# Kernel optimization log

Measured on AMD Instinct MI355X. Metric: run time of the kernel, lower is better.

Reference implementation:

```python
import jax, jax.numpy as jnp
from jax import lax
import numpy as np


D_MODEL = 1024
BATCH = 8
SEQ = 8192
DEPTH = 1
DEC_BATCH = 8
DEC_SEQ = 2048

GRID_W = 64
PLE_DIM = 256
POOL_WIDTH = 1024
POOL_GROUPS = 4
POOL_GROUP_WIDTH = POOL_WIDTH // POOL_GROUPS
POOL_WINDOWS = (2, 4, 8, 16)
N_Q_HEADS = 16
N_KV_HEADS = 4
HEADS_PER_KV = N_Q_HEADS // N_KV_HEADS
HEAD_DIM = 64
Q_WIDTH = N_Q_HEADS * HEAD_DIM
KV_WIDTH = N_KV_HEADS * HEAD_DIM
ROPE_AXIS_DIM = HEAD_DIM // 2
ROPE_BASE = 10000.0
Q_BLOCK = 128
EPS = 1e-6
IN_SPLITS = (POOL_WIDTH, POOL_WIDTH, Q_WIDTH, KV_WIDTH, KV_WIDTH, Q_WIDTH, D_MODEL, D_MODEL)
IN_WIDTH = sum(IN_SPLITS)
SPLIT_POINTS = tuple(int(v) for v in np.cumsum(IN_SPLITS)[:-1])


def rms_norm(x, g):
    xf = x.astype(jnp.float32)
    y = xf * lax.rsqrt(jnp.mean(xf * xf, axis=-1, keepdims=True) + EPS)
    return (y * g.astype(jnp.float32)).astype(x.dtype)


def rope_1d(x, pos):
    dim = x.shape[-1]
    freqs = ROPE_BASE ** (-jnp.arange(0, dim, 2, dtype=jnp.float32) / dim)
    ang = pos[:, None] * freqs[None, :]
    cos = jnp.cos(ang)[None, :, None, :]
    sin = jnp.sin(ang)[None, :, None, :]
    xf = x.astype(jnp.float32)
    x1, x2 = xf[..., : dim // 2], xf[..., dim // 2:]
    out = jnp.concatenate([x1 * cos - x2 * sin, x2 * cos + x1 * sin], axis=-1)
    return out.astype(x.dtype)


def axial_rope(x, pos_row, pos_col):
    return jnp.concatenate([rope_1d(x[..., :ROPE_AXIS_DIM], pos_row),
                            rope_1d(x[..., ROPE_AXIS_DIM:], pos_col)], axis=-1)


def pool_mixer(u, pool_w, pool_scale):
    B, T, _ = u.shape
    uf = u.astype(jnp.float32)
    c = jnp.concatenate([jnp.zeros((B, 1, POOL_WIDTH), jnp.float32), jnp.cumsum(uf, axis=1)], axis=1)
    t = jnp.arange(T)
    groups = []
    for gi, w in enumerate(POOL_WINDOWS):
        sl = slice(gi * POOL_GROUP_WIDTH, (gi + 1) * POOL_GROUP_WIDTH)
        lo = jnp.clip(t - w // 2, 0, T)
        hi = jnp.clip(t + w - w // 2, 0, T)
        cnt = (hi - lo).astype(jnp.float32)
        cg = c[:, :, sl]
        mean = (cg[:, hi] - cg[:, lo]) / cnt[None, :, None]
        groups.append(mean - uf[..., sl])
    pooled = jnp.stack(groups, axis=2).astype(u.dtype)
    mixed = jnp.einsum('btgc,gcd->btgd', pooled, pool_w).reshape(B, T, POOL_WIDTH)
    return mixed * pool_scale


def block_attention(q, k, v):
    B, T, _, _ = q.shape
    n_blk = T // Q_BLOCK
    scale = HEAD_DIM ** -0.5
    qb = q.reshape(B, n_blk, Q_BLOCK, N_KV_HEADS, HEADS_PER_KV, HEAD_DIM)
    qb = jnp.moveaxis(qb, 1, 0)

    def one_block(qi):
        s = jnp.einsum('bqkgd,bskd->bkgqs', qi, k, preferred_element_type=jnp.float32) * scale
        p = jax.nn.softmax(s, axis=-1)
        return jnp.einsum('bkgqs,bskd->bqkgd', p.astype(v.dtype), v)

    o = lax.map(one_block, qb)
    return jnp.moveaxis(o, 0, 1).reshape(B, T, Q_WIDTH)


def encoder_layer(x, p_i, norm_pre, w_in, pool_w, pool_scale, w_branch_a, q_norm, k_norm,
                  w_branch_b, w_out, norm_post, ple_norm, w_ple_gate, w_ple_in):
    B, T, _ = x.shape
    rows = T // GRID_W
    pos_row = jnp.repeat(jnp.arange(rows, dtype=jnp.float32), GRID_W)
    pos_col = jnp.tile(jnp.arange(GRID_W, dtype=jnp.float32), rows)

    h = rms_norm(x, norm_pre)
    u = h @ w_in
    ua, za, q, k, v, zb, ma, mb = jnp.split(u, SPLIT_POINTS, axis=-1)

    a = pool_mixer(ua, pool_w, pool_scale) * jax.nn.silu(za)
    a = a @ w_branch_a

    q = rms_norm(q.reshape(B, T, N_Q_HEADS, HEAD_DIM), q_norm)
    k = rms_norm(k.reshape(B, T, N_KV_HEADS, HEAD_DIM), k_norm)
    v = v.reshape(B, T, N_KV_HEADS, HEAD_DIM)
    q = axial_rope(q, pos_row, pos_col)
    k = axial_rope(k, pos_row, pos_col)
    b = block_attention(q, k, v) * jax.nn.silu(zb)
    b = b @ w_branch_b

    merged = jax.nn.sigmoid(ma) * a + jax.nn.sigmoid(mb) * b
    x = x + rms_norm(merged @ w_out, norm_post)

    gate = jax.nn.sigmoid(rms_norm(x, ple_norm) @ w_ple_gate)
    return x + gate * (p_i @ w_ple_in)


def trunk(x, p, norm_pre, w_in, pool_w, pool_scale, w_branch_a, q_norm, k_norm,
          w_branch_b, w_out, norm_post, ple_norm, w_ple_gate, w_ple_in):
    for i in range(DEPTH):
        x = encoder_layer(x, p[i], norm_pre[i], w_in[i], pool_w[i], pool_scale[i], w_branch_a[i],
                          q_norm[i], k_norm[i], w_branch_b[i], w_out[i], norm_post[i],
                          ple_norm[i], w_ple_gate[i], w_ple_in[i])
    return x


def setup_inputs(seed: int = 0) -> dict:
    key = jax.random.key(seed)
    ks = jax.random.split(key, 20)
    f32 = jnp.float32

    def nrm(k, shape, scale=1.0):
        return jax.random.normal(k, shape, f32) * scale

    return {
        'x_prompt': nrm(ks[0], (BATCH, SEQ, D_MODEL)),
        'x_sample': nrm(ks[1], (DEC_BATCH, DEC_SEQ, D_MODEL)),
        'p_prompt': nrm(ks[2], (DEPTH, BATCH, SEQ, PLE_DIM)),
        'p_sample': nrm(ks[3], (DEPTH, DEC_BATCH, DEC_SEQ, PLE_DIM)),
        'norm_pre': 1.0 + nrm(ks[4], (DEPTH, D_MODEL), 0.05),
        'w_in': nrm(ks[5], (DEPTH, D_MODEL, IN_WIDTH), D_MODEL ** -0.5),
        'pool_w': nrm(ks[6], (DEPTH, POOL_GROUPS, POOL_GROUP_WIDTH, POOL_GROUP_WIDTH), POOL_GROUP_WIDTH ** -0.5),
        'pool_scale': 1.0 + nrm(ks[7], (DEPTH, POOL_WIDTH), 0.05),
        'w_branch_a': nrm(ks[8], (DEPTH, POOL_WIDTH, D_MODEL), POOL_WIDTH ** -0.5),
        'q_norm': 1.0 + nrm(ks[9], (DEPTH, HEAD_DIM), 0.05),
        'k_norm': 1.0 + nrm(ks[10], (DEPTH, HEAD_DIM), 0.05),
        'w_branch_b': nrm(ks[11], (DEPTH, Q_WIDTH, D_MODEL), Q_WIDTH ** -0.5),
        'w_out': nrm(ks[12], (DEPTH, D_MODEL, D_MODEL), D_MODEL ** -0.5),
        'norm_post': 1.0 + nrm(ks[13], (DEPTH, D_MODEL), 0.05),
        'ple_norm': 1.0 + nrm(ks[14], (DEPTH, D_MODEL), 0.05),
        'w_ple_gate': nrm(ks[15], (DEPTH, D_MODEL, D_MODEL), D_MODEL ** -0.5),
        'w_ple_in': nrm(ks[16], (DEPTH, PLE_DIM, D_MODEL), PLE_DIM ** -0.5),
    }


def reference(x_prompt, x_sample, p_prompt, p_sample, norm_pre, w_in, pool_w, pool_scale, w_branch_a,
              q_norm, k_norm, w_branch_b, w_out, norm_post, ple_norm, w_ple_gate, w_ple_in):
    y_prompt = trunk(x_prompt, p_prompt, norm_pre, w_in, pool_w, pool_scale, w_branch_a, q_norm, k_norm,
                     w_branch_b, w_out, norm_post, ple_norm, w_ple_gate, w_ple_in)
    y_sample = trunk(x_sample, p_sample, norm_pre, w_in, pool_w, pool_scale, w_branch_a, q_norm, k_norm,
                     w_branch_b, w_out, norm_post, ple_norm, w_ple_gate, w_ple_in)
    return (y_prompt, y_sample)
```

## Files before the change

kernel.hip:

```cpp
#include <hip/hip_runtime.h>
#include <hip/hip_cooperative_groups.h>
#include <hip/hip_bf16.h>
#include <cstdio>
#include <cstdint>
#include <cmath>
namespace cg = cooperative_groups;

namespace pg8 {
#define PG8_LAS __attribute__((address_space(3)))
typedef unsigned short bf16_t;
typedef short bf16x8 __attribute__((ext_vector_type(8)));
typedef float f32x4 __attribute__((ext_vector_type(4)));
typedef unsigned u32x4 __attribute__((ext_vector_type(4)));
constexpr int BM = 256, BK = 64, HALF = 128, HTB = HALF * BK * 2  , STAGE_BYTES = 8 * HTB, NXCD = 8, WGM = 8;

__host__ __device__ __forceinline__ int lds_byte(int r, int c) { const int st = (r >> 4) * 2 + (c >> 5), rr = r & 15, cc = c & 31, ob = rr * 64 + cc * 2; return st * 1024 + (ob ^ (((ob >> 9) & 1) << 5)); }
__host__ __device__ __forceinline__ void stage_rc(int b, int& R, int& C) { const int st = b / 1024, sb = b % 1024, swz = sb ^ (((sb >> 9) & 1) << 5); R = (st >> 1) * 16 + swz / 64; C = (st & 1) * 32 + (swz % 64) / 2; }
__host__ __device__ __forceinline__ int perm32(int rho) { const int n = rho >> 4, i = rho & 15; return 8 * (i >> 2) + 4 * n + (i & 3); }

struct Unit { int pm, pn; };
struct Gemm { const bf16_t* A; const bf16_t* A2; const bf16_t* Bt; int lda, ldb, K, K1; size_t a_pn_off; };

struct StaticOrder {
    int nM, nN, nwg, G, c;
// ... 331 lines not shown
template<int THRL> __device__ __forceinline__ void attn_unit(long qrow0,long kvrow0,int NT,int h,const bf16*Q,const bf16*__restrict__ K,const bf16*__restrict__ V,bf16*O,const bf16*__restrict__ Gt,char*shm){
  const int tid=threadIdx.x,lane=tid&63,r32=lane&31,hi=lane>>5; const int wid=__builtin_amdgcn_readfirstlane(tid>>6);
  const bf16*Qw=Q+(qrow0+wid*QBLK)*QP+h*D;
  const bf16*Kh=K+kvrow0*KP+(h>>2)*D,*Vh=V+kvrow0*KP+(h>>2)*D;
  const unsigned lds0=(unsigned)(uintptr_t)shm;
  float*wsf=(float*)(shm+LDS_WS)+wid*64;
  const bf16*ksrc=Kh+(long)lane*KP+wid*8;
  const bf16*vsrc=Vh+(long)(16*(wid&3)+(lane>>2))*KP+(wid>>2)*32+(lane&3)*8;
  const unsigned kdst=lds0+LDS_K+wid*1024, vdst=lds0+LDS_V+wid*1024;
  #define DMA_K(t,slot) glds16(ksrc+(long)(t)*KVBLK*KP,(unsigned)__builtin_amdgcn_readfirstlane(kdst+(slot)))
  #define DMA_V(t,slot) glds16(vsrc+(long)(t)*KVBLK*KP,(unsigned)__builtin_amdgcn_readfirstlane(vdst+(slot)))
  const int vb0=(int)(lds0+LDS_V)+((lane>>4)&1)*32+(lane&3)*8+(4*hi+((lane&15)>>2))*64;
  const char*Kbase=shm+LDS_K; bf16x8 kf[8];
  const lds_cptr shm3=(lds_cptr)shm; const lds_cptr kp0=shm3+LDS_K+hi*1024+r32*16; const lds_cptr vp0=shm3+LDS_V+((lane>>4)&1)*32+(lane&3)*8+(4*hi+((lane&15)>>2))*64;
  DMA_K(0,0);DMA_V(0,0);DMA_K(1,SLOTB);
  bf16x8 qr[4];
  #pragma unroll
  for(int d0=0;d0<4;++d0)qr[d0]=*reinterpret_cast<const bf16x8*>(&Qw[(long)r32*QP+d0*16+hi*8]);
  float mhat=0.f,l_reg=0.f;f32x16 o[2];o[0]=f32x16{};o[1]=f32x16{};f32x16 negm=f32x16{};asm volatile("":"+v"(negm));
  #define CMASK(P0,P1,t) do{}while(0)
  bool resc=false;
  #define START(P0,P1) do{ const float rm=rowmax(P0,P1); resc=false; \
    { const float dl=rm; mhat=fadd_s(mhat,dl); \
      _Pragma("unroll") for(int r=0;r<16;++r){P0[r]=fsub_s(P0[r],dl);P1[r]=fsub_s(P1[r],dl);} \
      _Pragma("unroll") for(int r=0;r<16;++r)negm[r]=-mhat; asm volatile("":"+v"(negm)); } \
    _Pragma("unroll") for(int r=0;r<16;++r)P0[r]=__builtin_amdgcn_exp2f(P0[r]); }while(0)
  #define RESC() do{ if(resc){ asm volatile("s_waitcnt lgkmcnt(0)":::"memory"); \
      _Pragma("unroll") for(int d_=0;d_<2;++d_) _Pragma("unroll") for(int r=0;r<16;++r)o[d_][r]*=wsf[crow(r,hi)]; } }while(0)
  f32x16 pA0,pA1,pB0,pB1;
  int sl_prev=0,sl_cur=0,sl_next=SLOTB;
  #define ROT() do{sl_prev=sl_cur;sl_cur=sl_next;sl_next=(sl_next==(NSLOT-1)*SLOTB)?0:sl_next+SLOTB;}while(0)
  DMA_K(2,2*SLOTB);
  WAIT_BAR(3);
  qkt(pA0,pA1,Kbase,qr,negm,r32,hi);asm volatile("s_nop 15\n\ts_nop 7":"+v"(pA0),"+v"(pA1));CMASK(pA0,pA1,0);
  START(pA0,pA1);
  _Pragma("unroll") for(int r=0;r<16;++r)pA1[r]=__builtin_amdgcn_exp2f(pA1[r]);
  WAIT_BAR(0);
  DMA_K(3,0);DMA_V(1,SLOTB);
  ROT();
  kload8(kf,kp0+sl_cur);
  WAIT_BAR(2);
  s16x4 vlo[8],vhi[8]; u32x4 pw0,pw1,pw2,pw3;
  #define PKW(P,B) cvtpk_s(P[B],P[B+1])
  #define PAF(k) __builtin_bit_cast(bf16x8,pw##k)
  #define VFR(i) (bf16x8){vlo[i][0],vlo[i][1],vlo[i][2],vlo[i][3],vhi[i][0],vhi[i][1],vhi[i][2],vhi[i][3]}
  #define PIN(x) asm volatile("":"+v"(x))
  #define MX3(a,b,c) __builtin_fmaxf(__builtin_fmaxf((a),(b)),(c))
  #define GAPA(MF,A0,A1,A2,A3,W0,W1,PW) do{ MF; sacc+=A0; sacc+=A1; sacc+=A2; sacc+=A3; PIN(sacc); W0; W1; PIN(PW); SBAR(); }while(0)
  #define EX(v) __builtin_amdgcn_exp2f(v)
  #define GAPB(MF,X,B) do{ MF; X[B]=EX(X[B]); X[B+1]=EX(X[B+1]); X[B+2]=EX(X[B+2]); X[B+3]=EX(X[B+3]); PIN(X); SBAR(); }while(0)
  #define VRD(i) do{ vlo[i]=vtr(vp_+(((i)>>2)*4096+((i)&3)*1024)); vhi[i]=vtr(vp_+(((i)>>2)*4096+((i)&3)*1024+512)); }while(0)
  #define KRD(G,j) do{ if(G){ kload2(kf,kp0+sl_next,j); SBAR(); } }while(0)
  #define STEP(C0,C1,P0,P1,t,GK,GV,GL) do{ SBAR(); \
    const lds_cptr vp_=vp0+sl_prev; \
    VRD(0); SBAR(); float sacc=(P0[0]+P0[1]); \
    GAPA(C0=__builtin_amdgcn_mfma_f32_32x32x16_bf16(kf[0],qr[0],negm,0,0,0), P0[2],P0[3],P0[4],P0[5],     pw0[0]=PKW(P0,0), pw0[1]=PKW(P0,2), pw0); \
    VRD(4); SBAR(); GAPA(C1=__builtin_amdgcn_mfma_f32_32x32x16_bf16(kf[1],qr[0],negm,0,0,0), P0[6],P0[7],P0[8],P0[9],     pw0[2]=PKW(P0,4), pw0[3]=PKW(P0,6), pw0); \
    VRD(1); SBAR(); GAPA(C0=__builtin_amdgcn_mfma_f32_32x32x16_bf16(kf[2],qr[1],C0,0,0,0),   P0[10],P0[11],P0[12],P0[13], pw1[0]=PKW(P0,8), pw1[1]=PKW(P0,10), pw1); \
    VRD(5); SBAR(); GAPA(C1=__builtin_amdgcn_mfma_f32_32x32x16_bf16(kf[3],qr[1],C1,0,0,0),   P0[14],P0[15],P1[0],P1[1],   pw1[2]=PKW(P0,12),pw1[3]=PKW(P0,14), pw1); \
    VRD(2); SBAR(); GAPA(C0=__builtin_amdgcn_mfma_f32_32x32x16_bf16(kf[4],qr[2],C0,0,0,0),   P1[2],P1[3],P1[4],P1[5],     pw2[0]=PKW(P1,0), pw2[1]=PKW(P1,2), pw2); \
    VRD(6); SBAR(); GAPA(C1=__builtin_amdgcn_mfma_f32_32x32x16_bf16(kf[5],qr[2],C1,0,0,0),   P1[6],P1[7],P1[8],P1[9],     pw2[2]=PKW(P1,4), pw2[3]=PKW(P1,6), pw2); \
    VRD(3); SBAR(); GAPA(C0=__builtin_amdgcn_mfma_f32_32x32x16_bf16(kf[6],qr[3],C0,0,0,0),   P1[10],P1[11],P1[12],P1[13], pw3[0]=PKW(P1,8), pw3[1]=PKW(P1,10), pw3); \
    VRD(7); SBAR(); GAPA(C1=__builtin_amdgcn_mfma_f32_32x32x16_bf16(kf[7],qr[3],C1,0,0,0),   P1[14],P1[15],0.f,0.f,       pw3[2]=PKW(P1,12),pw3[3]=PKW(P1,14), pw3); \
    l_reg+=sacc; \
    if(GK){DMA_K((t)+3,sl_cur);} if(GV){DMA_V((t)+1,sl_next);} \
    CMASK(C0,C1,t); \
    { float a=MX3(C0[0],C0[1],C1[0]),b=MX3(C0[2],C0[3],C1[1]); a=MX3(a,C1[2],C1[3]); \
      _Pragma("unroll") for(int r=4;r<16;r+=4){a=MX3(a,C0[r],C0[r+1]);b=MX3(b,C0[r+2],C0[r+3]);a=MX3(a,C1[r],C1[r+1]);b=MX3(b,C1[r+2],C1[r+3]);} \
      float rm=__builtin_fmaxf(a,b); { auto rr=__builtin_amdgcn_permlane32_swap(__float_as_uint(rm),__float_as_uint(rm),false,false); rm=__builtin_fmaxf(__uint_as_float(rr[0]),__uint_as_float(rr[1])); } \
      resc=false; \
      if(__builtin_expect(__any(rm>(float)THRL),0)){ const float dl=__builtin_fmaxf(rm,0.f); mhat+=dl; \
        _Pragma("unroll") for(int r=0;r<16;++r){C0[r]-=dl;C1[r]-=dl;} \
        _Pragma("unroll") for(int r=0;r<16;++r)negm[r]=-mhat; asm volatile("":"+v"(negm)); \
        const float f=__builtin_amdgcn_exp2f(-dl); l_reg*=f; if(hi==0)wsf[r32]=f; resc=true; } } \
    SBAR(); \
    GAPB(o[0]=__builtin_amdgcn_mfma_f32_32x32x16_bf16(PAF(0),VFR(0),o[0],0,0,0), C0,0); \
    GAPB(o[1]=__builtin_amdgcn_mfma_f32_32x32x16_bf16(PAF(0),VFR(4),o[1],0,0,0), C0,4); \
    KRD(GL,0); GAPB(o[0]=__builtin_amdgcn_mfma_f32_32x32x16_bf16(PAF(1),VFR(1),o[0],0,0,0), C0,8); \
    KRD(GL,1); GAPB(o[1]=__builtin_amdgcn_mfma_f32_32x32x16_bf16(PAF(1),VFR(5),o[1],0,0,0), C0,12); \
    KRD(GL,2); GAPB(o[0]=__builtin_amdgcn_mfma_f32_32x32x16_bf16(PAF(2),VFR(2),o[0],0,0,0), C1,0); \
    KRD(GL,3); GAPB(o[1]=__builtin_amdgcn_mfma_f32_32x32x16_bf16(PAF(2),VFR(6),o[1],0,0,0), C1,4); \
    GAPB(o[0]=__builtin_amdgcn_mfma_f32_32x32x16_bf16(PAF(3),VFR(3),o[0],0,0,0), C1,8); \
    GAPB(o[1]=__builtin_amdgcn_mfma_f32_32x32x16_bf16(PAF(3),VFR(7),o[1],0,0,0), C1,12); \
    }while(0)
  int t=1;
  #undef CMASK
  #define CMASK(P0,P1,t) do{}while(0)
  for(;t+5<NT;t+=2){
    STEP(pB0,pB1,pA0,pA1,t,true,true,true);     WAIT_BAR(2); RESC(); ROT();
    STEP(pA0,pA1,pB0,pB1,t+1,true,true,true);   WAIT_BAR(2); RESC(); ROT();
  }
  #undef CMASK
  #define CMASK(P0,P1,t) do{}while(0)
  #define ENDW(tt) do{ if((tt)+3<NT){WAIT_BAR(2);} else if((tt)+2<NT){WAIT_BAR(1);} else {WAIT_BAR(0);} }while(0)
  for(;t+1<NT;t+=2){
    STEP(pB0,pB1,pA0,pA1,t,(t+3<NT),(t+1<NT),(t+1<NT));       ENDW(t);   RESC(); ROT();
    STEP(pA0,pA1,pB0,pB1,t+1,(t+4<NT),(t+2<NT),(t+2<NT));     ENDW(t+1); RESC(); ROT();
  }
  STEP(pB0,pB1,pA0,pA1,NT-1,false,false,false); RESC();
  { float sacc=pB0[0]+pB0[1]; _Pragma("unroll") for(int r=2;r<16;++r)sacc+=pB0[r]; _Pragma("unroll") for(int r=0;r<16;++r)sacc+=pB1[r]; l_reg+=sacc;
    pw0=(u32x4){PKW(pB0,0),PKW(pB0,2),PKW(pB0,4),PKW(pB0,6)};pw1=(u32x4){PKW(pB0,8),PKW(pB0,10),PKW(pB0,12),PKW(pB0,14)};pw2=(u32x4){PKW(pB1,0),PKW(pB1,2),PKW(pB1,4),PKW(pB1,6)};pw3=(u32x4){PKW(pB1,8),PKW(pB1,10),PKW(pB1,12),PKW(pB1,14)};
    SBAR(); pv(o,vb0+sl_cur,PAF(0),PAF(1),PAF(2),PAF(3)); }
  #undef PKW
  #undef PAF
  #undef VFR
  #undef PIN
  #undef MX3
  #undef GAPA
  #undef GAPB
  #undef EX
  #undef VRD
  #undef KRD
  #undef STEP
  #undef ENDW
  {auto rr=__builtin_amdgcn_permlane32_swap(__float_as_uint(l_reg),__float_as_uint(l_reg),false,false);l_reg=__uint_as_float(rr[0])+__uint_as_float(rr[1]);}
  if(hi==0)wsf[32+r32]=l_reg;asm volatile("s_waitcnt lgkmcnt(0)":::"memory");
  float rli[16];
  #pragma unroll
  for(int r=0;r<16;++r)rli[r]=__builtin_amdgcn_rcpf(wsf[32+crow(r,hi)]);
  bf16*Ow=O+(qrow0+wid*QBLK)*QP+h*D; const bf16*Gw=Gt+(qrow0+wid*QBLK)*QP+h*D;
  { bf16*stg=(bf16*)(shm+LDS_OST)+wid*2048;
    #pragma unroll
    for(int r=0;r<16;++r){const int orow=crow(r,hi);
      #pragma unroll
      for(int d0=0;d0<2;++d0)stg[orow*64+d0*32+r32]=__float2bfloat16(o[d0][r]*rli[r]);}
    asm volatile("s_waitcnt lgkmcnt(0)":::"memory");
    #pragma unroll
    for(int i=0;i<4;++i){const int row=i*8+(lane>>3),ch=lane&7; const u32x4 v=*(const u32x4*)(stg+row*64+ch*8); const u32x4 gv=*(const u32x4*)(Gw+(long)row*QP+ch*8); ATTN_STORE16(Ow+(long)row*QP+ch*8,mulgate(v,gv));} }
  asm volatile("s_waitcnt lgkmcnt(0)\n\ts_barrier":::"memory");
  #undef DMA_K
  #undef DMA_V
  #undef CMASK
  #undef START
  #undef RESC
  #undef ROT
}
constexpr int ATTN_LDS_BYTES=LDS_BYTES;
#undef SBAR
#undef WAIT_BAR
}

constexpr int NWAVES = 8;
constexpr int D = 1024, TP = 8192, TS = 2048, NB = 8;
constexpr int MP = NB * TP, MS = NB * TS, M = MP + MS;
constexpr int INW = 6656, PLE = 256;
constexpr float EPS = 1e-6f;
#ifndef MK_N_LAUNCHES
#define MK_N_LAUNCHES 1
#endif
constexpr int N_LAUNCHES = MK_N_LAUNCHES;
constexpr int N_PHASES = 8;

constexpr size_t MiB = 1u << 20;
constexpr size_t WS_WIN = 2 * MiB;
constexpr size_t WS_WPOOL = 15 * MiB;
constexpr size_t WS_WAB = 16 * MiB;
constexpr size_t WS_WO = 20 * MiB;
constexpr size_t WS_WG = 22 * MiB;
constexpr size_t WS_WPLE = 24 * MiB;
constexpr size_t WS_PBF = 26 * MiB;
constexpr size_t WS_RA = 80 * MiB;
constexpr size_t WS_RB = 240 * MiB;
constexpr size_t WS_RC = 400 * MiB;
constexpr size_t WS_RD = 560 * MiB;
constexpr size_t WS_RE = 720 * MiB;
constexpr size_t WS_RK = 880 * MiB;
constexpr size_t WS_RV = 920 * MiB;
constexpr size_t WS_END = 960 * MiB;

constexpr int RING_BYTES = 131072;
constexpr int LDS_BYTES = 147456;

#define GAS __attribute__((address_space(1)))
#define LAS __attribute__((address_space(3)))
typedef unsigned short bf16;
typedef unsigned v4u __attribute__((ext_vector_type(4)));
typedef unsigned v2u __attribute__((ext_vector_type(2)));
typedef float f32x4 __attribute__((ext_vector_type(4)));
#define LDS_WAIT() asm volatile("s_waitcnt lgkmcnt(0)" ::: "memory")
#define VM_WAIT() asm volatile("s_waitcnt vmcnt(0)" ::: "memory")
__device__ __forceinline__ unsigned pk2(float lo, float hi) { return pg8::cvt_pk_bf16(lo, hi); }
__device__ __forceinline__ float blo(unsigned w) { return __uint_as_float(w << 16); }
__device__ __forceinline__ float bhi(unsigned w) { return __uint_as_float(w & 0xffff0000u); }

struct Args {
    const float *x_p, *x_s, *p_p, *p_s, *norm_pre, *w_in, *pool_w, *pool_scale, *w_a, *q_norm, *k_norm, *w_b, *w_out, *norm_post, *ple_norm, *w_gate, *w_ple;
    float* out; unsigned char* ws; int ph_lo, ph_hi;
};

__device__ __forceinline__ float wave_sum(float v) {
#pragma unroll
    for (int o = 1; o < 64; o <<= 1) v += __shfl_xor(v, o);
    return v;
}
__device__ __forceinline__ void p0_transpose_item(const float* W, int K, int N, bf16* WT, int row_off, int ldt, int koff, LAS float* scr, int item, int lane) {
    const int nblk = N / 32, kb = item / nblk, nb = item % nblk, k0 = 64 * kb, n0 = 32 * nb;
#pragma unroll 8
    for (int i = 0; i < 32; ++i) { const int kk = 2 * i + (lane >> 5); scr[kk * 33 + (lane & 31)] = W[(size_t)(k0 + kk) * N + n0 + (lane & 31)]; }
    LDS_WAIT(); asm volatile("" ::: "memory");
    const int c = lane & 7;
#pragma unroll
    for (int j = 0; j < 4; ++j) { const int n = (lane >> 3) + 8 * j; const LAS float* s = scr + (8 * c) * 33 + n;
        v4u o; o.x = pk2(s[0 * 33], s[1 * 33]); o.y = pk2(s[2 * 33], s[3 * 33]); o.z = pk2(s[4 * 33], s[5 * 33]); o.w = pk2(s[6 * 33], s[7 * 33]);
        *(GAS v4u*)(WT + (size_t)(row_off + n0 + n) * ldt + koff + k0 + 8 * c) = o; }
    LDS_WAIT(); asm volatile("" ::: "memory");
}
__device__ __forceinline__ const float* xrow_ptr(const Args& a, int m) { return m < MP ? a.x_p + (size_t)m * D : a.x_s + (size_t)(m - MP) * D; }

__device__ __forceinline__ void phase0(const Args& a, LAS unsigned char* lds, int vcu, int G) {
    int tid = threadIdx.x; asm volatile("" : "+v"(tid));
    const int lane = tid & 63, wave = __builtin_amdgcn_readfirstlane(tid >> 6);
    LAS float* scr = (LAS float*)(lds + wave * 16384);
    const int gw = vcu * NWAVES + wave, NGW = G * NWAVES;
    unsigned char* ws = a.ws;
    constexpr int I_IN = (D / 64) * (INW / 32), I_POOL = (256 / 64) * (256 / 32), I_SQ = (D / 64) * (D / 32), I_PLE = (PLE / 64) * (D / 32);
    constexpr int NITEMS = I_IN + 4 * I_POOL + 4 * I_SQ + I_PLE;
    for (int it = gw; it < NITEMS; it += NGW) {
        int r = it;
        if (r < I_IN) { p0_transpose_item(a.w_in, D, INW, (bf16*)(ws + WS_WIN), 0, D, 0, scr, r, lane); continue; } r -= I_IN;
        if (r < 4 * I_POOL) { const int g = r / I_POOL; p0_transpose_item(a.pool_w + (size_t)g * 65536, 256, 256, (bf16*)(ws + WS_WPOOL), g * 256, 256, 0, scr, r % I_POOL, lane); continue; } r -= 4 * I_POOL;
        if (r < I_SQ) { p0_transpose_item(a.w_a, D, D, (bf16*)(ws + WS_WAB), 0, 2048, 0, scr, r, lane); continue; } r -= I_SQ;
        if (r < I_SQ) { p0_transpose_item(a.w_b, D, D, (bf16*)(ws + WS_WAB), 0, 2048, 1024, scr, r, lane); continue; } r -= I_SQ;
        if (r < I_SQ) { p0_transpose_item(a.w_out, D, D, (bf16*)(ws + WS_WO), 0, D, 0, scr, r, lane); continue; } r -= I_SQ;
        if (r < I_SQ) { p0_transpose_item(a.w_gate, D, D, (bf16*)(ws + WS_WG), 0, D, 0, scr, r, lane); continue; } r -= I_SQ;
        p0_transpose_item(a.w_ple, PLE, D, (bf16*)(ws + WS_WPLE), 0, PLE, 0, scr, r, lane);
    }
    f32x4 gpre[4];
#pragma unroll
    for (int j = 0; j < 4; ++j) gpre[j] = ((const GAS f32x4*)a.norm_pre)[lane + 64 * j];
    bf16* H = (bf16*)(ws + WS_RA); bf16* PB = (bf16*)(ws + WS_PBF);
    for (int m = gw; m < M; m += NGW) {
        const GAS f32x4* xr = (const GAS f32x4*)xrow_ptr(a, m) + lane;
        f32x4 v[4]; float s = 0.f;
#pragma unroll
        for (int j = 0; j < 4; ++j) { v[j] = xr[64 * j]; s += (v[j].x * v[j].x + v[j].y * v[j].y) + (v[j].z * v[j].z + v[j].w * v[j].w); }
        const float rstd = 1.0f / sqrtf(wave_sum(s) * (1.f / D) + EPS);
        GAS v2u* o8 = (GAS v2u*)(H + (size_t)m * D) + lane;
#pragma unroll
        for (int j = 0; j < 4; ++j) { const f32x4 y = v[j] * rstd * gpre[j]; o8[64 * j] = (v2u){pk2(y.x, y.y), pk2(y.z, y.w)}; }
        const float* prow = m < MP ? a.p_p + (size_t)m * PLE : a.p_s + (size_t)(m - MP) * PLE;
        const f32x4 pv = ((const GAS f32x4*)prow)[lane];
        ((GAS v2u*)(PB + (size_t)m * PLE))[lane] = (v2u){pk2(pv.x, pv.y), pk2(pv.z, pv.w)};
    }
}

__device__ __forceinline__ void normrope16(bf16* ptr, int t, int qd, const float* gain, float scale) {
    const v4u w0 = ((const GAS v4u*)ptr)[0], w1 = ((const GAS v4u*)ptr)[1];
    float av[16];
    av[0] = blo(w0.x); av[1] = bhi(w0.x); av[2] = blo(w0.y); av[3] = bhi(w0.y); av[4] = blo(w0.z); av[5] = bhi(w0.z); av[6] = blo(w0.w); av[7] = bhi(w0.w);
    av[8] = blo(w1.x); av[9] = bhi(w1.x); av[10] = blo(w1.y); av[11] = bhi(w1.y); av[12] = blo(w1.z); av[13] = bhi(w1.z); av[14] = blo(w1.w); av[15] = bhi(w1.w);
    float ss = 0.f;
#pragma unroll
    for (int i = 0; i < 16; ++i) ss += av[i] * av[i];
    ss += __shfl_xor(ss, 1); ss += __shfl_xor(ss, 2);
    const float rstd = 1.0f / sqrtf(ss * (1.f / 64.f) + EPS);
    const float pos = (qd < 2) ? (float)(t >> 6) : (float)(t & 63);
    const float sgn = (qd & 1) ? 1.f : -1.f;
    float o[16];
#pragma unroll
    for (int i4 = 0; i4 < 4; ++i4) { const f32x4 g = ((const GAS f32x4*)(gain + qd * 16))[i4];
        av[4 * i4 + 0] *= rstd * g.x; av[4 * i4 + 1] *= rstd * g.y; av[4 * i4 + 2] *= rstd * g.z; av[4 * i4 + 3] *= rstd * g.w; }
#pragma unroll
    for (int i = 0; i < 16; ++i) {
        const float pr = __shfl_xor(av[i], 1);
        const float freq = __builtin_amdgcn_exp2f(-(float)i * 0.83048202372184058696f);
        float rev = pos * freq * 0.15915494309189533577f; rev = __builtin_amdgcn_fractf(rev);
        const float sn = __builtin_amdgcn_sinf(rev), cs = __builtin_amdgcn_cosf(rev);
        o[i] = (av[i] * cs + sgn * pr * sn) * scale;
    }
    v4u r0, r1;
    r0.x = pk2(o[0], o[1]); r0.y = pk2(o[2], o[3]); r0.z = pk2(o[4], o[5]); r0.w = pk2(o[6], o[7]);
    r1.x = pk2(o[8], o[9]); r1.y = pk2(o[10], o[11]); r1.z = pk2(o[12], o[13]); r1.w = pk2(o[14], o[15]);
    ((GAS v4u*)ptr)[0] = r0; ((GAS v4u*)ptr)[1] = r1;
}
__device__ __forceinline__ int tok_of_row(int m) { return m < MP ? (m & (TP - 1)) : (m & (TS - 1)); }
__device__ __forceinline__ void phase2(const Args& a, int vcu, int G) {
    int tid = threadIdx.x; asm volatile("" : "+v"(tid));
    const int lane = tid & 63, wave = __builtin_amdgcn_readfirstlane(tid >> 6);
    unsigned char* ws = a.ws;
    bf16* Q = (bf16*)(ws + WS_RD); bf16* K = (bf16*)(ws + WS_RK);
    const int gw = vcu * NWAVES + wave, NGW = G * NWAVES;
    constexpr float C2 = 0.125f * 1.4426950408889634f;
    for (int m = gw; m < M; m += NGW) normrope16(Q + (size_t)m * D + lane * 16, tok_of_row(m), lane & 3, a.q_norm, C2);
    for (int m4 = gw; m4 < M / 4; m4 += NGW) { const int m = m4 * 4 + (lane >> 4); normrope16(K + (size_t)m * 256 + (lane & 15) * 16, tok_of_row(m), lane & 3, a.k_norm, 1.0f); }
    const bf16* UA = (const bf16*)(ws + WS_RB); bf16* PO = (bf16*)(ws + WS_RA);
    const int cc = tid & 31, rsub = tid >> 5;
    for (int it = vcu; it < (M / 64) * 4; it += G) {
        const int g = it & 3, rb = it >> 2, half = 1 << g;
#pragma unroll 1
        for (int rr = 0; rr < 4; ++rr) {
            const int m = rb * 64 + rr * 16 + rsub;
            const int T = m < MP ? TP : TS, s0 = m < MP ? (m & ~(TP - 1)) : (m & ~(TS - 1)), t = m - s0;
            const int lo = max(t - half, 0), hi = min(t + half, T);
            float acc[8];
#pragma unroll
            for (int e = 0; e < 8; ++e) acc[e] = 0.f;
            const bf16* colp = UA + (size_t)s0 * D + g * 256 + cc * 8;
#pragma unroll 1
            for (int s = lo; s < hi; ++s) { const v4u w = *(const GAS v4u*)(colp + (size_t)s * D);
                acc[0] += blo(w.x); acc[1] += bhi(w.x); acc[2] += blo(w.y); acc[3] += bhi(w.y); acc[4] += blo(w.z); acc[5] += bhi(w.z); acc[6] += blo(w.w); acc[7] += bhi(w.w); }
            const v4u own = *(const GAS v4u*)(colp + (size_t)t * D);
            const float inv = 1.0f / (float)(hi - lo);
            v4u o; o.x = pk2(acc[0] * inv - blo(own.x), acc[1] * inv - bhi(own.x)); o.y = pk2(acc[2] * inv - blo(own.y), acc[3] * inv - bhi(own.y));
            o.z = pk2(acc[4] * inv - blo(own.z), acc[5] * inv - bhi(own.z)); o.w = pk2(acc[6] * inv - blo(own.w), acc[7] * inv - bhi(own.w));
            *(GAS v4u*)(PO + (size_t)m * D + g * 256 + cc * 8) = o;
        }
    }
}

__device__ __forceinline__ void phase6(const Args& a, int vcu, int G) {
    int tid = threadIdx.x; asm volatile("" : "+v"(tid));
    const int lane = tid & 63, wave = __builtin_amdgcn_readfirstlane(tid >> 6);
    unsigned char* ws = a.ws;
    const bf16* Y = (const bf16*)(ws + WS_RA); bf16* H2 = (bf16*)(ws + WS_RB);
    const int gw = vcu * NWAVES + wave, NGW = G * NWAVES;
    f32x4 gpost[4], gple[4];
#pragma unroll
    for (int j = 0; j < 4; ++j) { gpost[j] = ((const GAS f32x4*)a.norm_post)[lane + 64 * j]; gple[j] = ((const GAS f32x4*)a.ple_norm)[lane + 64 * j]; }
    for (int m = gw; m < M; m += NGW) {
        const GAS f32x4* xr = (const GAS f32x4*)xrow_ptr(a, m) + lane;
        const GAS v2u* yr = (const GAS v2u*)(Y + (size_t)m * D) + lane;
        f32x4 xv[4], yv[4]; float s = 0.f;
#pragma unroll
        for (int j = 0; j < 4; ++j) { xv[j] = xr[64 * j]; const v2u w = yr[64 * j]; yv[j] = (f32x4){blo(w.x), bhi(w.x), blo(w.y), bhi(w.y)};
            s += (yv[j].x * yv[j].x + yv[j].y * yv[j].y) + (yv[j].z * yv[j].z + yv[j].w * yv[j].w); }
        const float rstd = 1.0f / sqrtf(wave_sum(s) * (1.f / D) + EPS);
        float s2 = 0.f;
        GAS f32x4* orow = (GAS f32x4*)(a.out + (size_t)m * D) + lane;
#pragma unroll
        for (int j = 0; j < 4; ++j) { xv[j] = xv[j] + yv[j] * rstd * gpost[j]; orow[64 * j] = xv[j];
            s2 += (xv[j].x * xv[j].x + xv[j].y * xv[j].y) + (xv[j].z * xv[j].z + xv[j].w * xv[j].w); }
        const float rstd2 = 1.0f / sqrtf(wave_sum(s2) * (1.f / D) + EPS);
        GAS v2u* o8 = (GAS v2u*)(H2 + (size_t)m * D) + lane;
#pragma unroll
        for (int j = 0; j < 4; ++j) { const f32x4 y = xv[j] * rstd2 * gple[j]; o8[64 * j] = (v2u){pk2(y.x, y.y), pk2(y.z, y.w)}; }
    }
}

__device__ __forceinline__ bool attn_next(int i, int vcu, int G, long& qrow0, long& kvrow0, int& NT, int& h) {
    int samp, b, qb;
    if (G == 256) {
        if (i >= 20) return false;
        const int x = vcu >> 5, j = vcu & 31; b = x;
        if (i < 16) { samp = 0; h = (i >> 2) * 4 + (i & 3); qb = j; }
        else { samp = 1; h = (i - 16) * 4 + (j >> 3); qb = j & 7; }
    } else {
        const int uid = vcu + i * G; if (uid >= 5120) return false;
        if (uid < 4096) { samp = 0; b = uid >> 9; h = (uid >> 5) & 15; qb = uid & 31; }
        else { const int r = uid - 4096; samp = 1; b = r >> 7; h = (r >> 3) & 15; qb = r & 7; }
    }
    if (!samp) { kvrow0 = (long)b * TP; NT = TP / 64; } else { kvrow0 = (long)MP + (long)b * TS; NT = TS / 64; }
    qrow0 = kvrow0 + qb * 256;
    return true;
}

__global__ void __launch_bounds__(NWAVES * 64, 2) fwd_megakernel(Args args) {
    extern __shared__ __attribute__((aligned(16))) unsigned char lds_raw[];
    LAS unsigned char* lds = (LAS unsigned char*)lds_raw;
    const int G = gridDim.x; const int bx = blockIdx.x; const int vcu = (G % 8 == 0) ? (bx % 8) * (G / 8) + bx / 8 : bx;
    cg::grid_group grid = cg::this_grid();
    unsigned char* ws = args.ws;
    const int lo = args.ph_lo, hi = args.ph_hi;
#ifndef PH_MASK
#define PH_MASK 0xFF
#endif
#define IN(k) ((((PH_MASK) >> (k)) & 1) && lo <= (k) && (k) < hi)
#define SEAM(k) do { if (IN(k) && IN((k) + 1)) { VM_WAIT(); grid.sync(); VM_WAIT(); } } while (0)
    bf16* RA = (bf16*)(ws + WS_RA); bf16* RB = (bf16*)(ws + WS_RB); bf16* RC = (bf16*)(ws + WS_RC); bf16* RD = (bf16*)(ws + WS_RD); bf16* RE = (bf16*)(ws + WS_RE);
    bf16* RK = (bf16*)(ws + WS_RK); bf16* RV = (bf16*)(ws + WS_RV);
    bf16* MA = (bf16*)args.out; bf16* MB = (bf16*)args.out + (size_t)M * D;

    if (IN(0)) { phase0(args, lds, vcu, G); }
    SEAM(0);
    if (IN(1)) {
        pg8::Gemm g{RA, RA, (const bf16*)(ws + WS_WIN), D, D, D, D, 0};
        pg8::StaticOrder S; S.init(M, INW, G, bx);
        pg8::EpiIn E{RB, RC, RD, RK, RV, RE, MA, MB};
        pg8::gemm_phase<pg8::EpiIn, pg8::StaticOrder, true, true>(lds, g, S, E);
    }
    SEAM(1);
    if (IN(2)) { phase2(args, vcu, G); }
    SEAM(2);
    if (IN(3)) {
        long qrow0, kvrow0; int NT, h;
        for (int i = 0; attn_next(i, vcu, G, qrow0, kvrow0, NT, h); ++i)
            attn_body::attn_unit<8>(qrow0, kvrow0, NT, h, (const attn_body::bf16*)RD, (const attn_body::bf16*)RK, (const attn_body::bf16*)RV, (attn_body::bf16*)RD, (const attn_body::bf16*)RE, (char*)lds_raw);
        pg8::Gemm g{RA, RA, (const bf16*)(ws + WS_WPOOL), D, 256, 256, 256, 512};
        pg8::StaticOrder S; S.init(M, D, G, bx);
        pg8::EpiPool E{RB, RC, args.pool_scale};
        pg8::gemm_phase<pg8::EpiPool, pg8::StaticOrder, true, true>(lds, g, S, E);
    }
    SEAM(3);
    if (IN(4)) {
        pg8::Gemm g{RB, RD, (const bf16*)(ws + WS_WAB), D, 2048, 2048, 1024, 0};
        pg8::StaticOrder S; S.init(M, D, G, bx);
        pg8::EpiMerge E{RC, MA, MB};
        pg8::gemm_phase<pg8::EpiMerge, pg8::StaticOrder, true, true>(lds, g, S, E);
    }
    SEAM(4);
    if (IN(5)) {
        { pg8::Gemm g{RC, RC, (const bf16*)(ws + WS_WO), D, D, D, D, 0};
          pg8::StaticOrder S; S.init(M, D, G, bx);
          pg8::EpiPlain E{RA, D};
          pg8::gemm_phase<pg8::EpiPlain, pg8::StaticOrder, true, true>(lds, g, S, E); }
        { pg8::Gemm g{(const bf16*)(ws + WS_PBF), (const bf16*)(ws + WS_PBF), (const bf16*)(ws + WS_WPLE), PLE, PLE, PLE, PLE, 0};
          pg8::StaticOrder S; S.init(M, D, G, bx);
          pg8::EpiPlain E{RD, D};
          pg8::gemm_phase<pg8::EpiPlain, pg8::StaticOrder, true, true>(lds, g, S, E); }
    }
    SEAM(5);
    if (IN(6)) { phase6(args, vcu, G); }
    SEAM(6);
    if (IN(7)) {
        pg8::Gemm g{RB, RB, (const bf16*)(ws + WS_WG), D, D, D, D, 0};
        pg8::StaticOrder S; S.init(M, D, G, bx);
        pg8::EpiFinal E{args.out, RD};
        pg8::gemm_phase<pg8::EpiFinal, pg8::StaticOrder, true, true>(lds, g, S, E);
    }
#undef IN
#undef SEAM
}

extern "C" void kernel_launch(void* const* d_in, const int* in_sizes, int n_in, void* d_out, int out_size, void* d_ws, size_t ws_size, hipStream_t stream) {
    static int grid = 0;
    if (grid == 0) {
        if (n_in != 17 || in_sizes[0] != MP * D || in_sizes[1] != MS * D || out_size != M * D || ws_size < WS_END) {
            fprintf(stderr, "kernel_launch: unexpected shapes (n_in %d, in0 %d, out %d, ws %zu); nothing launched\n", n_in, n_in > 0 ? in_sizes[0] : -1, out_size, ws_size); grid = -1; return; }
        int dev = 0, cus = 0, per_cu = 0;
        if (hipGetDevice(&dev) != hipSuccess || hipDeviceGetAttribute(&cus, hipDeviceAttributeMultiprocessorCount, dev) != hipSuccess) { fprintf(stderr, "kernel_launch: device query failed\n"); grid = -1; return; }
        if (hipFuncSetAttribute((const void*)fwd_megakernel, hipFuncAttributeMaxDynamicSharedMemorySize, LDS_BYTES) != hipSuccess) { fprintf(stderr, "kernel_launch: hipFuncSetAttribute failed\n"); grid = -1; return; }
        if (hipOccupancyMaxActiveBlocksPerMultiprocessor(&per_cu, (const void*)fwd_megakernel, NWAVES * 64, LDS_BYTES) != hipSuccess || per_cu < 1) { fprintf(stderr, "kernel_launch: occupancy query says %d\n", per_cu); per_cu = 1; }
        (void)hipGetLastError();
        grid = cus * 1;
        (void)per_cu;
    }
    if (grid < 0) return;
    Args a{};
    a.x_p = (const float*)d_in[0]; a.x_s = (const float*)d_in[1]; a.p_p = (const float*)d_in[2]; a.p_s = (const float*)d_in[3]; a.norm_pre = (const float*)d_in[4];
    a.w_in = (const float*)d_in[5]; a.pool_w = (const float*)d_in[6]; a.pool_scale = (const float*)d_in[7]; a.w_a = (const float*)d_in[8]; a.q_norm = (const float*)d_in[9];
    a.k_norm = (const float*)d_in[10]; a.w_b = (const float*)d_in[11]; a.w_out = (const float*)d_in[12]; a.norm_post = (const float*)d_in[13]; a.ple_norm = (const float*)d_in[14];
    a.w_gate = (const float*)d_in[15]; a.w_ple = (const float*)d_in[16];
    a.out = (float*)d_out; a.ws = (unsigned char*)d_ws;
    if (N_LAUNCHES == 1) {
        a.ph_lo = 0; a.ph_hi = N_PHASES;
        void* kargs[] = {&a};
        hipError_t e = hipLaunchCooperativeKernel((const void*)fwd_megakernel, dim3(grid), dim3(NWAVES * 64), kargs, LDS_BYTES, stream);
        if (e != hipSuccess) fprintf(stderr, "kernel_launch: cooperative launch failed: %s (grid %d)\n", hipGetErrorString(e), grid);
    } else {
        for (int ph = 0; ph < N_PHASES; ++ph) {
            a.ph_lo = ph; a.ph_hi = ph + 1;
            hipLaunchKernelGGL(fwd_megakernel, dim3(grid), dim3(NWAVES * 64), LDS_BYTES, stream, a);
        }
    }
}
```

Measured before the change: 5.729 ms.

## Replace cooperative grid syncs with hierarchical per-XCD atomic barrier

Most phase seams now use a custom two-level barrier instead of the cooperative-groups grid.sync: workgroups first meet on a per-XCD counter, then one leader per XCD meets on a global counter. Per-XCD membership counts are discovered at the first barrier and cached in LDS, and the control words are zeroed with a memset before each launch. The aim is to cut the cost of grid-wide synchronisation across chiplets, at the cost of an extra memset and hand-written spin loops with timeout escapes. It also adds a compile-time DUP_MASK that repeats phases for timing experiments; this is off by default.

Result: no change. 5.632 ms (-1.7%).

```diff
diff --git a/kernel.hip b/kernel.hip
--- a/kernel.hip
+++ b/kernel.hip
@@ -507,6 +507,7 @@
 constexpr int N_PHASES = 8;
 
 constexpr size_t MiB = 1u << 20;
+constexpr size_t WS_CTL = 0, CTL_ZERO_BYTES = 64 * 1024;
 constexpr size_t WS_WIN = 2 * MiB;
 constexpr size_t WS_WPOOL = 15 * MiB;
 constexpr size_t WS_WAB = 16 * MiB;
@@ -525,6 +526,7 @@
 
 constexpr int RING_BYTES = 131072;
 constexpr int LDS_BYTES = 147456;
+constexpr int MISC_OFF = RING_BYTES;
 
 #define GAS __attribute__((address_space(1)))
 #define LAS __attribute__((address_space(3)))
@@ -537,6 +539,74 @@
 __device__ __forceinline__ unsigned pk2(float lo, float hi) { return pg8::cvt_pk_bf16(lo, hi); }
 __device__ __forceinline__ float blo(unsigned w) { return __uint_as_float(w << 16); }
 __device__ __forceinline__ float bhi(unsigned w) { return __uint_as_float(w & 0xffff0000u); }
+
+#define XB_TMO      128
+#define XB_XCNT(j)  (256  + 64 * (j))
+#define XB_XSUB(j)  (1280 + 64 * (j))
+#define XB_XGEN(j)  (2304 + 64 * (j))
+#define XB_TOP      3328
+#define XB_TOPGEN   3392
+#define XCD_BAR_WORDS 3456
+#define XB_SPIN_CAP (1u << 18)
+
+__device__ __forceinline__ unsigned xb_ld(unsigned* p)              { return __hip_atomic_load(p, __ATOMIC_RELAXED, __HIP_MEMORY_SCOPE_AGENT); }
+__device__ __forceinline__ unsigned xb_add(unsigned* p, unsigned v) { return __hip_atomic_fetch_add(p, v, __ATOMIC_RELAXED, __HIP_MEMORY_SCOPE_AGENT); }
+__device__ __forceinline__ unsigned xb_xcc_id() { return (unsigned)__builtin_amdgcn_s_getreg((3 << 11) | 20) & 0xFu; }
+#define XB_SPIN(cond, bar) do { unsigned _sp = 0; while (cond) { __builtin_amdgcn_s_sleep(1); \
+    if ((++_sp & 255u) == 0u) { if (xb_ld(&(bar)[XB_TMO])) break; if (_sp > XB_SPIN_CAP) { atomicAdd(&(bar)[XB_TMO], 1u); break; } } } } while (0)
+
+struct XcdBarrier {
+    unsigned* bar; unsigned x;
+    volatile LAS unsigned* st;
+};
+
+__device__ __forceinline__ XcdBarrier xcd_barrier_post(unsigned* bar, volatile LAS unsigned* st) {
+    XcdBarrier b; b.bar = bar; b.x = xb_xcc_id(); b.st = st;
+    if (threadIdx.x == 0) (void)xb_add(&bar[XB_XCNT(b.x)], 1u);
+    return b;
+}
+__device__ __forceinline__ void xcd_barrier_complete(unsigned* bar, unsigned x, unsigned& nloc, unsigned& nx) {
+    const unsigned G = gridDim.x * gridDim.y * gridDim.z;
+    unsigned sum, cnt, mine, sp = 0u;
+    for (;;) {
+        sum = 0u; cnt = 0u; mine = 0u;
+#pragma unroll
+        for (unsigned j = 0; j < 16; ++j) { const unsigned c = xb_ld(&bar[XB_XCNT(j)]); sum += c; cnt += (c > 0u) ? 1u : 0u; mine = (j == x) ? c : mine; }
+        if (sum == G) break;
+        __builtin_amdgcn_s_sleep(1);
+        if ((++sp & 255u) == 0u) { if (xb_ld(&bar[XB_TMO])) break; if (sp > XB_SPIN_CAP) { atomicAdd(&bar[XB_TMO], 1u); break; } }
+    }
+    nloc = mine > 0u ? mine : 1u; nx = cnt > 0u ? cnt : 1u;
+}
+
+__device__ __forceinline__ void xcd_barrier(const XcdBarrier& b) {
+    asm volatile("s_waitcnt vmcnt(0)" ::: "memory");
+    __syncthreads();
+    if (threadIdx.x == 0) {
+        unsigned* bar = b.bar;
+        __builtin_amdgcn_s_waitcnt(0);
+        unsigned nloc = b.st[0], nx = b.st[1];
+        if (nloc == 0u) { xcd_barrier_complete(bar, b.x, nloc, nx); b.st[0] = nloc; b.st[1] = nx; }
+        const unsigned old = xb_add(&bar[XB_XSUB(b.x)], 1u);
+        const unsigned gen = old / nloc;
+        if (old + 1u == (gen + 1u) * nloc) {
+            __builtin_amdgcn_fence(__ATOMIC_RELEASE, "agent");
+            asm volatile("s_waitcnt vmcnt(0)" ::: "memory");
+            const unsigned og = xb_add(&bar[XB_TOP], 1u);
+            const unsigned tg = og / nx;
+            if (og + 1u == (tg + 1u) * nx) xb_add(&bar[XB_TOPGEN], 1u);
+            else XB_SPIN(xb_ld(&bar[XB_TOPGEN]) == tg, bar);
+            __builtin_amdgcn_fence(__ATOMIC_ACQUIRE, "agent");
+            xb_add(&bar[XB_XGEN(b.x)], 1u);
+            asm volatile("s_waitcnt vmcnt(0)" ::: "memory");
+        } else {
+            XB_SPIN(xb_ld(&bar[XB_XGEN(b.x)]) == gen, bar);
+            __builtin_amdgcn_fence(__ATOMIC_ACQUIRE, "agent");
+            asm volatile("s_waitcnt vmcnt(0)" ::: "memory");
+        }
+    }
+    __syncthreads();
+}
 
 struct Args {
     const float *x_p, *x_s, *p_p, *p_s, *norm_pre, *w_in, *pool_w, *pool_scale, *w_a, *q_norm, *k_norm, *w_b, *w_out, *norm_post, *ple_norm, *w_gate, *w_ple;
@@ -720,14 +790,22 @@
 #define PH_MASK 0xFF
 #endif
 #define IN(k) ((((PH_MASK) >> (k)) & 1) && lo <= (k) && (k) < hi)
-#define SEAM(k) do { if (IN(k) && IN((k) + 1)) { VM_WAIT(); grid.sync(); VM_WAIT(); } } while (0)
+#ifndef DUP_MASK
+#define DUP_MASK 0
+#endif
+#define REPS(k) ((((DUP_MASK) >> (k)) & 1) ? 2 : 1)
+#define SEAM(k) do { if (IN(k) && IN((k) + 1)) { if ((k) == 0) { VM_WAIT(); grid.sync(); VM_WAIT(); } else { xcd_barrier(bar); } } } while (0)
+    volatile LAS unsigned* MISC = (volatile LAS unsigned*)(lds + MISC_OFF);
+    if (threadIdx.x < 32) MISC[threadIdx.x] = 0u;
+    __syncthreads();
+    XcdBarrier bar = xcd_barrier_post((unsigned*)(ws + WS_CTL), MISC);
     bf16* RA = (bf16*)(ws + WS_RA); bf16* RB = (bf16*)(ws + WS_RB); bf16* RC = (bf16*)(ws + WS_RC); bf16* RD = (bf16*)(ws + WS_RD); bf16* RE = (bf16*)(ws + WS_RE);
     bf16* RK = (bf16*)(ws + WS_RK); bf16* RV = (bf16*)(ws + WS_RV);
     bf16* MA = (bf16*)args.out; bf16* MB = (bf16*)args.out + (size_t)M * D;
 
-    if (IN(0)) { phase0(args, lds, vcu, G); }
+    if (IN(0)) { for (int rep = 0; rep < REPS(0); ++rep) phase0(args, lds, vcu, G); }
     SEAM(0);
-    if (IN(1)) {
+    if (IN(1)) for (int rep = 0; rep < REPS(1); ++rep) {
         pg8::Gemm g{RA, RA, (const bf16*)(ws + WS_WIN), D, D, D, D, 0};
         pg8::StaticOrder S; S.init(M, INW, G, bx);
         pg8::EpiIn E{RB, RC, RD, RK, RV, RE, MA, MB};
@@ -738,22 +816,23 @@
     SEAM(2);
     if (IN(3)) {
         long qrow0, kvrow0; int NT, h;
+        for (int rep = 0; rep < REPS(3); ++rep)
         for (int i = 0; attn_next(i, vcu, G, qrow0, kvrow0, NT, h); ++i)
-            attn_body::attn_unit<8>(qrow0, kvrow0, NT, h, (const attn_body::bf16*)RD, (const attn_body::bf16*)RK, (const attn_body::bf16*)RV, (attn_body::bf16*)RD, (const attn_body::bf16*)RE, (char*)lds_raw);
+            attn_body::attn_unit<8>(qrow0, kvrow0, NT, h, (const attn_body::bf16*)RD, (const attn_body::bf16*)RK, (const attn_body::bf16*)RV, (attn_body::bf16*)((REPS(3) == 2 && rep == 0) ? RB : RD), (const attn_body::bf16*)RE, (char*)lds_raw);
         pg8::Gemm g{RA, RA, (const bf16*)(ws + WS_WPOOL), D, 256, 256, 256, 512};
         pg8::StaticOrder S; S.init(M, D, G, bx);
         pg8::EpiPool E{RB, RC, args.pool_scale};
         pg8::gemm_phase<pg8::EpiPool, pg8::StaticOrder, true, true>(lds, g, S, E);
     }
     SEAM(3);
-    if (IN(4)) {
+    if (IN(4)) for (int rep = 0; rep < REPS(4); ++rep) {
         pg8::Gemm g{RB, RD, (const bf16*)(ws + WS_WAB), D, 2048, 2048, 1024, 0};
         pg8::StaticOrder S; S.init(M, D, G, bx);
         pg8::EpiMerge E{RC, MA, MB};
         pg8::gemm_phase<pg8::EpiMerge, pg8::StaticOrder, true, true>(lds, g, S, E);
     }
     SEAM(4);
-    if (IN(5)) {
+    if (IN(5)) for (int rep = 0; rep < REPS(5); ++rep) {
         { pg8::Gemm g{RC, RC, (const bf16*)(ws + WS_WO), D, D, D, D, 0};
           pg8::StaticOrder S; S.init(M, D, G, bx);
           pg8::EpiPlain E{RA, D};
@@ -764,7 +843,7 @@
           pg8::gemm_phase<pg8::EpiPlain, pg8::StaticOrder, true, true>(lds, g, S, E); }
     }
     SEAM(5);
-    if (IN(6)) { phase6(args, vcu, G); }
+    if (IN(6)) { for (int rep = 0; rep < REPS(6); ++rep) phase6(args, vcu, G); }
     SEAM(6);
     if (IN(7)) {
         pg8::Gemm g{RB, RB, (const bf16*)(ws + WS_WG), D, D, D, D, 0};
@@ -790,6 +869,7 @@
         (void)per_cu;
     }
     if (grid < 0) return;
+    if (hipMemsetAsync((char*)d_ws + WS_CTL, 0, CTL_ZERO_BYTES, stream) != hipSuccess) { fprintf(stderr, "kernel_launch: memset of control words failed\n"); return; }
     Args a{};
     a.x_p = (const float*)d_in[0]; a.x_s = (const float*)d_in[1]; a.p_p = (const float*)d_in[2]; a.p_s = (const float*)d_in[3]; a.norm_pre = (const float*)d_in[4];
     a.w_in = (const float*)d_in[5]; a.pool_w = (const float*)d_in[6]; a.pool_scale = (const float*)d_in[7]; a.w_a = (const float*)d_in[8]; a.q_norm = (const float*)d_in[9];
```
